# Performance work log

Hardware: AMD Instinct MI355X
Metric: run time of the kernel (lower is better)

Reference implementation:

```python
import jax
import jax.numpy as jnp
from jax import lax
import numpy as np

D_MODEL = 1024
BATCH = 2
SEQ = 8192
DEPTH = 4

GRID_W = 64
CTX_LEN = 256
EPS = 1e-6

POOL_WIDTH = 512
POOL_WINDOWS = (2, 4, 8, 16)
POOL_GROUP = POOL_WIDTH // len(POOL_WINDOWS)

HY_WIDTH = 512
HY_EMB = 33
HY_BANDS = (HY_EMB - 1) // 2
HY_FILTER_HIDDEN = 64

MLA_HEADS = 8
QK_NOPE = 64
QK_ROPE = 32
QK_DIM = QK_NOPE + QK_ROPE
V_HEAD = 64
Q_LORA = 384
KV_LORA = 256
MLA_SCALE = QK_DIM ** -0.5
ROPE_BASE = 10000.0
Q_BLOCK = 128

D_FF = 4 * D_MODEL
N_BRANCH = 3
N_MOD = 6

OFF_POOL = 0
OFF_HY = OFF_POOL + POOL_WIDTH
OFF_Q = OFF_HY + 3 * HY_WIDTH
OFF_KV = OFF_Q + Q_LORA
OFF_GATE = OFF_KV + KV_LORA + QK_ROPE
D_IN = OFF_GATE + N_BRANCH * D_MODEL


def rmsnorm(x, g):
    xf = x.astype(jnp.float32)
    y = xf * lax.rsqrt(jnp.mean(xf * xf, axis=-1, keepdims=True) + EPS)
    return (y * g.astype(jnp.float32)).astype(x.dtype)


def axial_rope_tables(n_rows):
    f32 = jnp.float32
    rows = jnp.repeat(jnp.arange(n_rows, dtype=f32), GRID_W)
    cols = jnp.tile(jnp.arange(GRID_W, dtype=f32), n_rows)
    half = QK_ROPE // 2
    inv = ROPE_BASE ** (-jnp.arange(0, half, 2, dtype=f32) / half)
    ar = rows[:, None] * inv
    ac = cols[:, None] * inv
    ang = jnp.concatenate([ar, ar, ac, ac], axis=-1)
    return jnp.cos(ang), jnp.sin(ang)


def apply_axial_rope(x, cos, sin):
    q = QK_ROPE // 4
    rot = jnp.concatenate([-x[..., q:2 * q], x[..., :q], -x[..., 3 * q:], x[..., 2 * q:3 * q]], axis=-1)
    return x * cos.astype(x.dtype) + rot * sin.astype(x.dtype)


def pool_mixer(p, w_group, scale):
    f32 = jnp.float32
    b_, L, _ = p.shape
    pf = p.astype(f32)
    cs = jnp.concatenate([jnp.zeros((b_, 1, POOL_WIDTH), f32), jnp.cumsum(pf, axis=1)], axis=1)
    t = jnp.arange(L)
    outs = []
    for gi, w in enumerate(POOL_WINDOWS):
        lo = jnp.clip(t - w // 2, 0, L)
        hi = jnp.clip(t + w // 2, 0, L)
        sl = slice(gi * POOL_GROUP, (gi + 1) * POOL_GROUP)
        csg = cs[:, :, sl]
        mean = (jnp.take(csg, hi, axis=1) - jnp.take(csg, lo, axis=1)) / (hi - lo).astype(f32)[None, :, None]
        outs.append(mean - pf[:, :, sl])
    u = jnp.stack(outs, axis=2).astype(p.dtype)
    u = jnp.einsum('blgc,gcd->blgd', u, w_group).reshape(b_, L, POOL_WIDTH)
    return u * scale


def short_conv(u, w, b):
    up = jnp.pad(u, ((0, 0), (1, 1), (0, 0)))
    return up[:, :-2] * w[0] + up[:, 1:-1] * w[1] + up[:, 2:] * w[2] + b


def hyena_filter(L, w1, b1, freq1, w2, b2, freq2, w3, decay):
    f32 = jnp.float32
    t = jnp.linspace(0.0, 1.0, L, dtype=f32)[:, None]
    omega = 2.0 * np.pi * jnp.arange(L, dtype=f32)[:, None] / L
    bands = jnp.linspace(1e-4, HY_BANDS - 1, HY_BANDS, dtype=f32)[None, :]
    z = jnp.concatenate([t, jnp.cos(omega * bands), -jnp.sin(omega * bands)], axis=-1)
    hid = jnp.sin(freq1.astype(f32) * (z @ w1.astype(f32) + b1.astype(f32)))
    hid = jnp.sin(freq2.astype(f32) * (hid @ w2.astype(f32) + b2.astype(f32)))
    h = (hid @ w3.astype(f32)).reshape(L, 2, HY_WIDTH)
    h = h * jnp.exp(-t[:, :, None] * jnp.abs(decay.astype(f32)))
    h_fwd, h_bwd = h[:, 0], h[1:, 1]
    l1 = jnp.sum(jnp.abs(h_fwd), axis=0) + jnp.sum(jnp.abs(h_bwd), axis=0)
    filt = jnp.concatenate([h_fwd, jnp.zeros((1, HY_WIDTH), f32), h_bwd[::-1]], axis=0)
    return filt / l1


def long_conv(u, filt):
    L = u.shape[1]
    u_f = jnp.fft.rfft(u.astype(jnp.float32), n=2 * L, axis=1)
    f_f = jnp.fft.rfft(filt, n=2 * L, axis=0)
    y = jnp.fft.irfft(u_f * f_f[None], n=2 * L, axis=1)[:, :L]
    return y.astype(u.dtype)


def hyena_mixer(u, lp):
    L = u.shape[1]
    x0, x1, v = jnp.split(short_conv(u, lp['hy_conv_w'], lp['hy_conv_b']), 3, axis=-1)
    filt = hyena_filter(L, lp['hy_f_w1'], lp['hy_f_b1'], lp['hy_f_freq1'], lp['hy_f_w2'],
                        lp['hy_f_b2'], lp['hy_f_freq2'], lp['hy_f_w3'], lp['hy_decay'])
    zv = v * x1
    return x0 * (long_conv(zv, filt) + zv * lp['hy_bias'])


def mla_query(c_q, q_norm_g, w_uq, cos, sin):
    b_, L, _ = c_q.shape
    q = (rmsnorm(c_q, q_norm_g) @ w_uq).reshape(b_, L, MLA_HEADS, QK_DIM)
    if cos is None:
        return q
    q_pe = apply_axial_rope(q[..., QK_NOPE:], cos[None, :, None, :], sin[None, :, None, :])
    return jnp.concatenate([q[..., :QK_NOPE], q_pe], axis=-1)


def mla_kv(c_kv, kv_norm_g, w_ukv, cos, sin):
    b_, L, _ = c_kv.shape
    kv = (rmsnorm(c_kv[..., :KV_LORA], kv_norm_g) @ w_ukv).reshape(b_, L, MLA_HEADS, QK_NOPE + V_HEAD)
    k_nope, v = kv[..., :QK_NOPE], kv[..., QK_NOPE:]
    k_pe = c_kv[..., KV_LORA:]
    if cos is not None:
        k_pe = apply_axial_rope(k_pe, cos[None], sin[None])
    k_pe = jnp.broadcast_to(k_pe[:, :, None, :], (b_, L, MLA_HEADS, QK_ROPE))
    return jnp.concatenate([k_nope, k_pe], axis=-1), v


def attend(q, k, v):
    s = jnp.einsum('bqhd,bkhd->bhqk', q, k).astype(jnp.float32) * MLA_SCALE
    p = jax.nn.softmax(s, axis=-1).astype(v.dtype)
    return jnp.einsum('bhqk,bkhd->bqhd', p, v)


def blocked_attend(q, k, v):
    b_, L, H, dk = q.shape
    qb = q.reshape(b_, L // Q_BLOCK, Q_BLOCK, H, dk).transpose(1, 0, 2, 3, 4)
    ob = lax.map(lambda qi: attend(qi, k, v), qb)
    return ob.transpose(1, 0, 2, 3, 4).reshape(b_, L, H, V_HEAD)


def token_mix(proj, k_ctx, v_ctx, lp, cos, sin):
    b_, L, _ = proj.shape
    ga, gb, gc = jnp.split(jax.nn.sigmoid(proj[..., OFF_GATE:]), N_BRANCH, axis=-1)
    a = pool_mixer(proj[..., OFF_POOL:OFF_HY], lp['pool_w'], lp['pool_scale']) @ lp['pool_out']
    b = hyena_mixer(proj[..., OFF_HY:OFF_Q], lp) @ lp['hy_out']
    q = mla_query(proj[..., OFF_Q:OFF_KV], lp['q_norm_g'], lp['w_uq'], cos, sin)
    if cos is None:
        o = attend(q, k_ctx, v_ctx)
    else:
        k_lat, v_lat = mla_kv(proj[..., OFF_KV:OFF_GATE], lp['kv_norm_g'], lp['w_ukv'], cos, sin)
        o = blocked_attend(q, jnp.concatenate([k_ctx, k_lat], axis=1), jnp.concatenate([v_ctx, v_lat], axis=1))
    cm = o.reshape(b_, L, MLA_HEADS * V_HEAD) @ lp['w_o']
    return (ga * a + gb * b + gc * cm) @ lp['w_out']


def sq_relu_mlp(x, w1, w2):
    return jnp.square(jax.nn.relu(x @ w1)) @ w2


def setup_inputs(seed: int = 0) -> dict:
    key = jax.random.key(seed)
    ks = iter(jax.random.split(key, 40))
    f32 = jnp.float32

    def nrm(shape, s):
        return jax.random.normal(next(ks), shape, f32) * s

    def gain(shape):
        return 1.0 + nrm(shape, 0.02)

    L_ = DEPTH
    return {
        'x': nrm((BATCH, SEQ, D_MODEL), 1.0),
        'c': nrm((BATCH, D_MODEL), 1.0),
        'ctx': nrm((BATCH, CTX_LEN, D_MODEL), 1.0),
        'c_ctx': nrm((D_MODEL,), 1.0),
        'w_mod': nrm((L_, D_MODEL, N_MOD * D_MODEL), 0.5 * D_MODEL ** -0.5),
        'b_mod': nrm((L_, N_MOD * D_MODEL), 0.02),
        'norm1_g': gain((L_, D_MODEL)),
        'norm2_g': gain((L_, D_MODEL)),
        'w_in': nrm((L_, D_MODEL, D_IN), D_MODEL ** -0.5),
        'pool_w': nrm((L_, len(POOL_WINDOWS), POOL_GROUP, POOL_GROUP), POOL_GROUP ** -0.5),
        'pool_scale': 1.0 + nrm((L_, POOL_WIDTH), 0.1),
        'pool_out': nrm((L_, POOL_WIDTH, D_MODEL), POOL_WIDTH ** -0.5),
        'hy_conv_w': nrm((L_, 3, 3 * HY_WIDTH), 3 ** -0.5),
        'hy_conv_b': nrm((L_, 3 * HY_WIDTH), 0.02),
        'hy_f_w1': nrm((L_, HY_EMB, HY_FILTER_HIDDEN), HY_EMB ** -0.5),
        'hy_f_b1': nrm((L_, HY_FILTER_HIDDEN), 0.1),
        'hy_f_freq1': 1.0 + nrm((L_, HY_FILTER_HIDDEN), 0.1),
        'hy_f_w2': nrm((L_, HY_FILTER_HIDDEN, HY_FILTER_HIDDEN), HY_FILTER_HIDDEN ** -0.5),
        'hy_f_b2': nrm((L_, HY_FILTER_HIDDEN), 0.1),
        'hy_f_freq2': 1.0 + nrm((L_, HY_FILTER_HIDDEN), 0.1),
        'hy_f_w3': nrm((L_, HY_FILTER_HIDDEN, 2 * HY_WIDTH), HY_FILTER_HIDDEN ** -0.5),
        'hy_decay': jax.random.uniform(next(ks), (L_, 2, HY_WIDTH), f32, 3.0, 15.0),
        'hy_bias': nrm((L_, HY_WIDTH), 0.5),
        'hy_out': nrm((L_, HY_WIDTH, D_MODEL), HY_WIDTH ** -0.5),
        'q_norm_g': gain((L_, Q_LORA)),
        'w_uq': nrm((L_, Q_LORA, MLA_HEADS * QK_DIM), Q_LORA ** -0.5),
        'kv_norm_g': gain((L_, KV_LORA)),
        'w_ukv': nrm((L_, KV_LORA, MLA_HEADS * (QK_NOPE + V_HEAD)), KV_LORA ** -0.5),
        'w_o': nrm((L_, MLA_HEADS * V_HEAD, D_MODEL), (MLA_HEADS * V_HEAD) ** -0.5),
        'w_out': nrm((L_, D_MODEL, D_MODEL), D_MODEL ** -0.5),
        'w_ff1': nrm((L_, D_MODEL, D_FF), D_MODEL ** -0.5),
        'w_ff2': nrm((L_, D_FF, D_MODEL), D_FF ** -0.5),
        'final_g': gain((D_MODEL,)),
    }


def reference(x, c, ctx, c_ctx, w_mod, b_mod, norm1_g, norm2_g, w_in, pool_w, pool_scale, pool_out,
              hy_conv_w, hy_conv_b, hy_f_w1, hy_f_b1, hy_f_freq1, hy_f_w2, hy_f_b2, hy_f_freq2, hy_f_w3,
              hy_decay, hy_bias, hy_out, q_norm_g, w_uq, kv_norm_g, w_ukv, w_o, w_out, w_ff1, w_ff2,
              final_g):
    ROWS = x.shape[1] // GRID_W
    cos, sin = axial_rope_tables(ROWS)
    s_lat = jax.nn.silu(c)
    s_ctx = jax.nn.silu(c_ctx)
    h, hc = x, ctx
    for l in range(DEPTH):
        lp = {
            'pool_w': pool_w[l], 'pool_scale': pool_scale[l], 'pool_out': pool_out[l],
            'hy_conv_w': hy_conv_w[l], 'hy_conv_b': hy_conv_b[l],
            'hy_f_w1': hy_f_w1[l], 'hy_f_b1': hy_f_b1[l], 'hy_f_freq1': hy_f_freq1[l],
            'hy_f_w2': hy_f_w2[l], 'hy_f_b2': hy_f_b2[l], 'hy_f_freq2': hy_f_freq2[l],
            'hy_f_w3': hy_f_w3[l], 'hy_decay': hy_decay[l], 'hy_bias': hy_bias[l], 'hy_out': hy_out[l],
            'q_norm_g': q_norm_g[l], 'w_uq': w_uq[l], 'kv_norm_g': kv_norm_g[l], 'w_ukv': w_ukv[l],
            'w_o': w_o[l], 'w_out': w_out[l],
        }
        last = l == DEPTH - 1
        sh1, sc1, g1, sh2, sc2, g2 = jnp.split((s_lat @ w_mod[l] + b_mod[l])[:, None, :], N_MOD, axis=-1)
        mod_c = s_ctx @ w_mod[l] + b_mod[l]
        sh1c, sc1c = mod_c[:D_MODEL], mod_c[D_MODEL:2 * D_MODEL]
        xn = rmsnorm(h, norm1_g[l]) * (1 + sc1) + sh1
        xnc = rmsnorm(hc, norm1_g[l]) * (1 + sc1c) + sh1c
        if last:
            proj_c = None
            ckv_c = xnc @ w_in[l][:, OFF_KV:OFF_GATE]
# ... rest of the reference not shown
```

## Files before the change

### kernel.hip

```cpp
#include <hip/hip_runtime.h>
#include <hip/hip_cooperative_groups.h>
#include <cstdio>
namespace cg = cooperative_groups;

typedef unsigned short u16;
using bf16x8 = __attribute__((ext_vector_type(8))) short;
using f32x4 = __attribute__((ext_vector_type(4))) float;
using f32x16 = __attribute__((ext_vector_type(16))) float;

constexpr int D = 1024, SEQ = 8192, CTX = 256, SP = 8448, MROWS = 16896, NMT = 66;
constexpr int DIN = 5792, DINP = 5888, DFF = 4096;
constexpr int OFF_HY = 512, OFF_Q = 2048, OFF_KV = 2432, OFF_GATE = 2720;
constexpr int NT = 512;
constexpr float EPS = 1e-6f;

constexpr size_t WS_H = 0;
constexpr size_t WS_PROJ = WS_H + (size_t)MROWS * D * 4;
constexpr size_t WS_U = WS_PROJ + (size_t)MROWS * DINP * 2;
constexpr size_t WS_Y = WS_U + (size_t)MROWS * 512 * 2;
constexpr size_t WS_O = WS_Y + (size_t)MROWS * 512 * 2;
constexpr size_t WS_Q = WS_O + (size_t)MROWS * 512 * 2;
constexpr size_t WS_K = WS_Q + (size_t)16 * SP * 96 * 2;
constexpr size_t WS_VT = WS_K + (size_t)16 * SP * 96 * 2;
constexpr size_t WS_ZV = WS_VT + (size_t)16 * 64 * SP * 2;
// ... 617 lines not shown
      }
    }
  }
}

__device__ __forceinline__ void final_norm(const Ctx& p) {
  const int tidx = tid_l(), lane = tidx & 63, gw = blockIdx.x * 8 + (tidx >> 6), ngw = gridDim.x * 8;
  const float* h = (const float*)(p.ws + WS_H);
  const float* gain = pin(p, 32);
  for (int r0 = gw; r0 < 2 * SEQ; r0 += ngw) {
    int b = r0 >> 13, t = r0 & 8191, m = b * SP + CTX + t;
    const float4* hr = (const float4*)(h + (size_t)m * D) + lane;
    float4 v[4];
    float ss = 0.f;
#pragma unroll
    for (int j = 0; j < 4; ++j) { v[j] = hr[64 * j]; ss += v[j].x * v[j].x + v[j].y * v[j].y + v[j].z * v[j].z + v[j].w * v[j].w; }
    ss = wave_sum(ss);
    float r = rsqrtf(ss * (1.f / D) + EPS);
    float4* o = (float4*)(p.out + (size_t)r0 * D) + lane;
#pragma unroll
    for (int j = 0; j < 4; ++j) {
      float4 g = *(const float4*)(gain + lane * 4 + 256 * j);
      o[64 * j] = make_float4(v[j].x * r * g.x, v[j].y * r * g.y, v[j].z * r * g.z, v[j].w * r * g.w);
    }
  }
}

__device__ __forceinline__ void premix_task(const Ctx& p, int l, int task, char* smem) {
  const int tid = tid_l(), lane = tid & 63, wid = tid >> 6;
  const int part = task / 264, tile64 = task - part * 264;
  const int m0 = tile64 * 64, b = m0 / SP, pos0 = m0 - b * SP;
  const bool isctx = pos0 < CTX;
  const int s0 = isctx ? 0 : CTX, L = isctx ? CTX : SEQ, t0 = pos0 - s0;
  const size_t mb = (size_t)b * SP + s0;
  const u16* proj = (const u16*)(p.ws + WS_PROJ);
  if (part == 0) {
    u16* P = (u16*)smem;
#pragma unroll
    for (int i = tid; i < 80 * 64; i += NT) {
      int r = i >> 6, ch = i & 63, t = t0 - 8 + r;
      uint4 v = make_uint4(0, 0, 0, 0);
      if (t >= 0 && t < L) v = *(const uint4*)(proj + (mb + t) * DINP + ch * 8);
      *(uint4*)(P + r * 512 + ch * 8) = v;
    }
    __syncthreads();
    const int c = tid, g = c >> 7, hw = 1 << g;
    u16* U = (u16*)(p.ws + WS_U);
    float s = 0.f;
    for (int q = -hw; q < hw; ++q) s += bf2f(P[(8 + q) * 512 + c]);
#pragma unroll 4
    for (int tt = 0; tt < 64; ++tt) {
      int t = t0 + tt, lo = max(t - hw, 0), hi = min(t + hw, L);
      float u = s / (float)(hi - lo) - bf2f(P[(tt + 8) * 512 + c]);
      U[(mb + t) * 512 + c] = f2bf(u);
      s += bf2f(P[(tt + 8 + hw) * 512 + c]) - bf2f(P[(tt + 8 - hw) * 512 + c]);
    }
    __syncthreads();
  } else if (part <= 4) {
    const int ch0 = (part - 1) * 128;
    constexpr int PITCH = 136;
    u16* X = (u16*)smem;
    float* T = (float*)(smem + 3 * 66 * PITCH * 2 + 64);
#pragma unroll
    for (int ii = 0; ii < 7; ++ii) {
      const int i = tid + ii * NT;
      if (i >= 3 * 66 * 16) break;
      int pr = i / (66 * 16), rem = i - pr * 66 * 16, r = rem >> 4, ch = rem & 15, t = t0 - 1 + r;
      uint4 v = make_uint4(0, 0, 0, 0);
      if (t >= 0 && t < L) v = *(const uint4*)(proj + (mb + t) * DINP + OFF_HY + pr * 512 + ch0 + ch * 8);
      *(uint4*)(X + (pr * 66 + r) * PITCH + ch * 8) = v;
    }
    __syncthreads();
    const float* cw = pin(p, 12) + l * 3 * 1536;
    const float* cb = pin(p, 13) + l * 1536;
    {
      const int c = tid & 127, tq = tid >> 7, col = ch0 + c;
      const float w00 = cw[col], w01 = cw[1536 + col], w02 = cw[3072 + col], b0 = cb[col];
      const float w10 = cw[512 + col], w11 = cw[1536 + 512 + col], w12 = cw[3072 + 512 + col], b1 = cb[512 + col];
      const float w20 = cw[1024 + col], w21 = cw[1536 + 1024 + col], w22 = cw[3072 + 1024 + col], b2 = cb[1024 + col];
      const u16* X0 = X, *X1 = X + 66 * PITCH, *XV = X + 2 * 66 * PITCH;
      u16* Y = (u16*)(p.ws + WS_Y);
#pragma unroll 4
      for (int tt = tq * 16; tt < tq * 16 + 16; ++tt) {
        float x0 = w00 * bf2f(X0[tt * PITCH + c]) + w01 * bf2f(X0[(tt + 1) * PITCH + c]) + w02 * bf2f(X0[(tt + 2) * PITCH + c]) + b0;
        float x1 = w10 * bf2f(X1[tt * PITCH + c]) + w11 * bf2f(X1[(tt + 1) * PITCH + c]) + w12 * bf2f(X1[(tt + 2) * PITCH + c]) + b1;
        float vv = w20 * bf2f(XV[tt * PITCH + c]) + w21 * bf2f(XV[(tt + 1) * PITCH + c]) + w22 * bf2f(XV[(tt + 2) * PITCH + c]) + b2;
        Y[(mb + t0 + tt) * 512 + col] = f2bf(x0);
        T[c * 65 + tt] = x1 * vv;
      }
    }
    __syncthreads();
    {
      float* ZV = (float*)(p.ws + WS_ZV);
#pragma unroll 4
      for (int cc = 0; cc < 16; ++cc) {
        int c = wid * 16 + cc;
        ZV[((size_t)(ch0 + c) * SP + pos0 + lane) * 2 + b] = T[c * 65 + lane];
      }
    }
    __syncthreads();
  } else {
    u16* projw = (u16*)(p.ws + WS_PROJ);
    const float* qg = pin(p, 24) + l * 384;
    const float* kg = pin(p, 26) + l * 256;
    const float2* rope = (const float2*)(p.ws + WS_ROPE);
    u16* Kb = (u16*)(p.ws + WS_K);
#pragma unroll 2
    for (int rr = 0; rr < 8; ++rr) {
      int tt = wid * 8 + rr, pos = pos0 + tt;
      u16* row = projw + ((size_t)b * SP + pos) * DINP;
      unsigned* q32 = (unsigned*)(row + OFF_Q);
      unsigned* k32 = (unsigned*)(row + OFF_KV);
      unsigned v[3], w[2];
      float ss = 0.f, s2 = 0.f;
#pragma unroll
      for (int j = 0; j < 3; ++j) v[j] = q32[lane + 64 * j];
#pragma unroll
      for (int j = 0; j < 2; ++j) w[j] = k32[lane + 64 * j];
      const int rd = lane & 31;
      float val = bf2f(row[OFF_KV + 256 + rd]);
#pragma unroll
      for (int j = 0; j < 3; ++j) { float a = bf2f(v[j] & 0xffff), c2 = bf2f(v[j] >> 16); ss += a * a + c2 * c2; }
#pragma unroll
      for (int j = 0; j < 2; ++j) { float a = bf2f(w[j] & 0xffff), c2 = bf2f(w[j] >> 16); s2 += a * a + c2 * c2; }
      ss = wave_sum(ss);
      s2 = wave_sum(s2);
      float r = rsqrtf(ss * (1.f / 384.f) + EPS), r2 = rsqrtf(s2 * (1.f / 256.f) + EPS);
#pragma unroll
      for (int j = 0; j < 3; ++j) {
        int n = (lane + 64 * j) * 2;
        q32[lane + 64 * j] = pk2(bf2f(v[j] & 0xffff) * r * qg[n], bf2f(v[j] >> 16) * r * qg[n + 1]);
      }
#pragma unroll
      for (int j = 0; j < 2; ++j) {
        int n = (lane + 64 * j) * 2;
        k32[lane + 64 * j] = pk2(bf2f(w[j] & 0xffff) * r2 * kg[n], bf2f(w[j] >> 16) * r2 * kg[n + 1]);
      }
      float partner = shx(val, 8);
      if (!isctx) {
        int t = pos - CTX, idx = (rd < 16) ? (t >> 6) : (t & 63);
        float2 cs = rope[idx * 8 + (rd & 7)];
        float sgn = (rd & 8) ? 1.f : -1.f;
        val = val * cs.x + sgn * partner * cs.y;
      }
      if (lane < 32) {
        u16 o = f2bf(val);
#pragma unroll
        for (int hd = 0; hd < 8; ++hd) Kb[((size_t)(b * 8 + hd) * SP + pos) * 96 + 64 + rd] = o;
      }
    }
  }
}

__device__ __forceinline__ void bf_fwd(float2* X, int base, int q, float2 w1) {
  float2 w2 = cmul(w1, w1), w3 = cmul(w2, w1);
  float2 a0 = X[base], a1 = X[base + q], a2 = X[base + 2 * q], a3 = X[base + 3 * q];
  float2 s02 = make_float2(a0.x + a2.x, a0.y + a2.y), d02 = make_float2(a0.x - a2.x, a0.y - a2.y);
  float2 s13 = make_float2(a1.x + a3.x, a1.y + a3.y), d13 = make_float2(a1.x - a3.x, a1.y - a3.y);
  X[base] = make_float2(s02.x + s13.x, s02.y + s13.y);
  X[base + q] = cmul(make_float2(d02.x + d13.y, d02.y - d13.x), w1);
  X[base + 2 * q] = cmul(make_float2(s02.x - s13.x, s02.y - s13.y), w2);
  X[base + 3 * q] = cmul(make_float2(d02.x - d13.y, d02.y + d13.x), w3);
}
__device__ __forceinline__ void bf_inv(float2* X, int base, int q, float2 w1) {
  w1.y = -w1.y;
  float2 w2 = cmul(w1, w1), w3 = cmul(w2, w1);
  float2 b0 = X[base], c1 = cmul(X[base + q], w1), c2 = cmul(X[base + 2 * q], w2), c3 = cmul(X[base + 3 * q], w3);
  float2 s02 = make_float2(b0.x + c2.x, b0.y + c2.y), d02 = make_float2(b0.x - c2.x, b0.y - c2.y);
  float2 s13 = make_float2(c1.x + c3.x, c1.y + c3.y), d13 = make_float2(c1.x - c3.x, c1.y - c3.y);
  X[base] = make_float2(s02.x + s13.x, s02.y + s13.y);
  X[base + q] = make_float2(d02.x - d13.y, d02.y + d13.x);
  X[base + 2 * q] = make_float2(s02.x - s13.x, s02.y - s13.y);
  X[base + 3 * q] = make_float2(d02.x + d13.y, d02.y - d13.x);
}
template <bool INV>
__device__ __forceinline__ void fft_pass(float2* X, const float2* __restrict__ tw, int lq, int tid) {
  const int q = 1 << lq, sh = 12 - lq;
  if (lq == 12) {
    float2 w[8];
#pragma unroll
    for (int b8 = 0; b8 < 8; ++b8) w[b8] = tw[b8 * NT + tid];
#pragma unroll
    for (int b8 = 0; b8 < 8; ++b8) { int u = b8 * NT + tid; if (INV) bf_inv(X, u, q, w[b8]); else bf_fwd(X, u, q, w[b8]); }
  } else if (lq == 10) {
    float2 wA = tw[tid << 2], wB = tw[(512 + tid) << 2];
#pragma unroll 2
    for (int b8 = 0; b8 < 8; ++b8) {
      int u = b8 * NT + tid, j = u & 1023, base = ((u >> 10) << 12) + j;
      float2 w = (b8 & 1) ? wB : wA;
      if (INV) bf_inv(X, base, q, w); else bf_fwd(X, base, q, w);
    }
  } else {
    const int j = tid & (q - 1);
    float2 w = tw[j << sh];
#pragma unroll 2
    for (int b8 = 0; b8 < 8; ++b8) {
      int u = b8 * NT + tid, base = ((u >> lq) << (lq + 2)) + j;
      if (INV) bf_inv(X, base, q, w); else bf_fwd(X, base, q, w);
    }
  }
  __syncthreads();
}
__device__ __forceinline__ void fft_dif(float2* X, const float2* __restrict__ tw) {
  const int tid = tid_l();
  for (int lq = 12; lq >= 0; lq -= 2) fft_pass<false>(X, tw, lq, tid);
}
__device__ __forceinline__ void fft_dit_inv(float2* X, const float2* __restrict__ tw) {
  const int tid = tid_l();
  for (int lq = 0; lq <= 12; lq += 2) fft_pass<true>(X, tw, lq, tid);
}
__device__ __forceinline__ float block_sum(float v, float* red) {
  v = wave_sum(v);
  __syncthreads();
  { const int tb = tid_l(); if ((tb & 63) == 0) red[tb >> 6] = v; }
  __syncthreads();
  float s = red[0] + red[1] + red[2] + red[3] + red[4] + red[5] + red[6] + red[7];
  __syncthreads();
  return s;
}

__device__ __forceinline__ void fft_task(const Ctx& p, int l, int c, char* smem) {
  float2* X = (float2*)smem;
  float* aux = (float*)(smem + AUX_OFF);
  float* red = aux + 128;
  const int tid = tid_l();
  const float2* tw = (const float2*)(p.ws + WS_TW);
  const float* w3 = pin(p, 20) + (size_t)l * 64 * 1024;
  if (tid < 64) { aux[tid] = w3[tid * 1024 + c]; aux[64 + tid] = w3[tid * 1024 + 512 + c]; }
  __syncthreads();
  const float dF = fabsf(pin(p, 21)[(l * 2 + 0) * 512 + c]), dB = fabsf(pin(p, 21)[(l * 2 + 1) * 512 + c]);
  const float bias = pin(p, 22)[l * 512 + c];
  float2* zp = (float2*)(p.ws + WS_ZV) + (size_t)c * SP;
  float l1 = 0.f;
  {
    const u16* ff = (const u16*)((const char*)p.out + WO_FILT) + (size_t)c * 8192 + tid;
    const u16* fb = ff + (size_t)512 * 8192;
    u16 rf[16], rb[16];
#pragma unroll
    for (int i = 0; i < 16; ++i) { rf[i] = ff[i * NT]; rb[i] = fb[i * NT]; }
#pragma unroll
    for (int i = 0; i < 16; ++i) {
      int t = i * NT + tid;
      float tl = (float)t * (1.f / 8191.f);
      float hf = bf2f(rf[i]) * expf(-tl * dF);
      float hb = bf2f(rb[i]) * expf(-tl * dB);
      X[t] = make_float2(hf, 0.f);
      if (t >= 1) { X[16384 - t] = make_float2(hb, 0.f); l1 += fabsf(hf) + fabsf(hb); }
      else { X[8192] = make_float2(0.f, 0.f); l1 += fabsf(hf); }
    }
  }
  float l1tot = block_sum(l1, red);
  fft_dif(X, tw);
  float2 F[32];
  {
    float s = 1.f / (l1tot * 16384.f);
#pragma unroll
    for (int i = 0; i < 32; ++i) { float2 v = X[i * NT + tid]; F[i] = make_float2(v.x * s, v.y * s); }
  }
  __syncthreads();
#pragma unroll 8
  for (int i = 0; i < 16; ++i) {
    int t = i * NT + tid;
    X[t] = zp[CTX + t];
    X[8192 + t] = make_float2(0.f, 0.f);
  }
  __syncthreads();
  fft_dif(X, tw);
#pragma unroll
  for (int i = 0; i < 32; ++i) { int idx = i * NT + tid; X[idx] = cmul(X[idx], F[i]); }
  __syncthreads();
  fft_dit_inv(X, tw);
  {
    float2 zz[16];
#pragma unroll
    for (int i = 0; i < 16; ++i) zz[i] = zp[CTX + i * NT + tid];
#pragma unroll
    for (int i = 0; i < 16; ++i) {
      int t = i * NT + tid;
      float2 y = X[t];
      zp[CTX + t] = make_float2(y.x + bias * zz[i].x, y.y + bias * zz[i].y);
    }
  }
  __syncthreads();
  {
    float* hFc = (float*)smem;
    float* hBc = hFc + 256;
    float2* zc = (float2*)(hBc + 256);
    float l1c = 0.f;
    if (tid < 256) {
      int t = tid;
      const float* hc = (const float*)(p.ws + WS_HID2C) + (size_t)l * 64 * 256 + t;
      float hf = 0.f, hb = 0.f;
#pragma unroll 16
      for (int k = 0; k < 64; ++k) { float v = hc[k * 256]; hf += v * aux[k]; hb += v * aux[64 + k]; }
      float tl = (float)t * (1.f / 255.f);
      hf *= expf(-tl * dF);
      hb *= expf(-tl * dB);
      hFc[t] = hf;
      hBc[t] = hb;
      l1c = fabsf(hf) + (t >= 1 ? fabsf(hb) : 0.f);
      zc[t] = zp[t];
    }
    float l1ct = block_sum(l1c, red);
    const int bb = tid >> 8, t = tid & 255;
    float acc = 0.f;
    for (int s = 0; s < 256; ++s) {
      float kf = (s <= t) ? hFc[t - s] : hBc[s - t];
      float2 z = zc[s];
      acc += kf * (bb ? z.y : z.x);
    }
    float2 z = zc[t];
    ((float*)zp)[t * 2 + bb] = acc / l1ct + bias * (bb ? z.y : z.x);
    __syncthreads();
  }
}

constexpr int AT_KP = 208, AT_VP = 136, AT_STAGE = 64 * AT_KP + 64 * AT_VP;
__device__ __forceinline__ void attn_task(const Ctx& p, int bh, int qb, char* smem) {
  const int tid = tid_l(), wid = tid >> 6, lane = tid & 63, r = lane & 31, hh = lane >> 5;
  const u16* Qp = (const u16*)(p.ws + WS_Q) + ((size_t)bh * SP + qb * 256) * 96;
  const u16* Kp = (const u16*)(p.ws + WS_K) + (size_t)bh * SP * 96;
  const u16* Vp = (const u16*)(p.ws + WS_VT) + (size_t)bh * 64 * SP;
  const int nkt = (qb == 0) ? 4 : 132;
  bf16x8 qf[6];
#pragma unroll
  for (int ks = 0; ks < 6; ++ks) qf[ks] = *(const bf16x8*)(Qp + (size_t)(wid * 32 + r) * 96 + ks * 16 + hh * 8);
  f32x16 o0, o1;
#pragma unroll
  for (int i = 0; i < 16; ++i) { o0[i] = 0.f; o1[i] = 0.f; }
  float mrun = 0.f, lrun = 0.f;
  const u16* src[3];
  int dst[3], kstep[3];
#pragma unroll
  for (int i = 0; i < 3; ++i) {
    int ch = tid + i * NT;
    if (ch < 768) { int row = ch / 12, cc = ch - row * 12; src[i] = Kp + (size_t)row * 96 + cc * 8; dst[i] = row * AT_KP + cc * 16; kstep[i] = 64 * 96; }
    else { int v = ch - 768, row = (v >> 3) & 63, cc = v & 7; src[i] = Vp + (size_t)row * SP + cc * 8; dst[i] = 64 * AT_KP + row * AT_VP + cc * 16; kstep[i] = 64; }
  }
  const bool has3 = tid < 256;
  uint4 st[3];
#define AT_LOAD(t)                                                                                   \
  do {                                                                                               \
    st[0] = *(const uint4*)(src[0] + (size_t)(t) * kstep[0]);                                        \
    st[1] = *(const uint4*)(src[1] + (size_t)(t) * kstep[1]);                                        \
    if (has3) st[2] = *(const uint4*)(src[2] + (size_t)(t) * kstep[2]);                              \
  } while (0)
#define AT_WRITE1(i, base)                                                                           \
  do {                                                                                               \
    uint2* d_ = (uint2*)((base) + dst[i]);                                                           \
    d_[0] = make_uint2(st[i].x, st[i].y);                                                            \
    d_[1] = make_uint2(st[i].z, st[i].w);                                                            \
  } while (0)
#define AT_WRITE(buf)                                                                                \
  do {                                                                                               \
    char* base_ = smem + (buf) * AT_STAGE;                                                           \
    AT_WRITE1(0, base_); AT_WRITE1(1, base_);                                                        \
    if (has3) AT_WRITE1(2, base_);                                                                   \
  } while (0)
  AT_LOAD(0);
  AT_WRITE(0);
  __syncthreads();
  for (int t = 0; t < nkt; ++t) {
    const int cur = t & 1;
    if (t + 1 < nkt) AT_LOAD(t + 1);
    const char* Ks = smem + cur * AT_STAGE;
    const char* Vs = Ks + 64 * AT_KP;
    f32x16 s0, s1;
    {
      const float nm = -mrun;
#pragma unroll
      for (int i = 0; i < 16; ++i) { s0[i] = nm; s1[i] = nm; }
    }
#pragma unroll
    for (int ks = 0; ks < 6; ++ks) {
      bf16x8 a0 = *(const bf16x8*)(Ks + r * AT_KP + ks * 32 + hh * 16);
      bf16x8 a1 = *(const bf16x8*)(Ks + (32 + r) * AT_KP + ks * 32 + hh * 16);
      s0 = __builtin_amdgcn_mfma_f32_32x32x16_bf16(a0, qf[ks], s0, 0, 0, 0);
      s1 = __builtin_amdgcn_mfma_f32_32x32x16_bf16(a1, qf[ks], s1, 0, 0, 0);
    }
    float mx = fmaxf(s0[0], s1[0]);
#pragma unroll
    for (int i = 1; i < 16; ++i) mx = fmaxf(mx, fmaxf(s0[i], s1[i]));
    mx = fmaxf(mx, shx(mx, 32));
    if (__any(mx > 8.f)) {
      const float delta = mx > 8.f ? mx : 0.f;
      const float alpha = __builtin_amdgcn_exp2f(-delta);
      mrun += delta;
      lrun *= alpha;
#pragma unroll
      for (int i = 0; i < 16; ++i) { s0[i] -= delta; s1[i] -= delta; o0[i] *= alpha; o1[i] *= alpha; }
    }
    float ps = 0.f;
#pragma unroll
    for (int i = 0; i < 16; ++i) { s0[i] = __builtin_amdgcn_exp2f(s0[i]); s1[i] = __builtin_amdgcn_exp2f(s1[i]); ps += s0[i] + s1[i]; }
    lrun += ps;
#pragma unroll
    for (int kb = 0; kb < 2; ++kb) {
#pragma unroll
      for (int sI = 0; sI < 2; ++sI) {
        union { bf16x8 v; unsigned u[4]; } pu;
#pragma unroll
        for (int j = 0; j < 4; ++j) pu.u[j] = kb == 0 ? pk2(s0[8 * sI + 2 * j], s0[8 * sI + 2 * j + 1]) : pk2(s1[8 * sI + 2 * j], s1[8 * sI + 2 * j + 1]);
        const bf16x8 pf = pu.v;
        const int koff = (kb * 32 + 16 * sI + 4 * hh) * 2;
        union { bf16x8 v; uint2 h2[2]; } va, vb;
        va.h2[0] = *(const uint2*)(Vs + r * AT_VP + koff);
        va.h2[1] = *(const uint2*)(Vs + r * AT_VP + koff + 16);
        vb.h2[0] = *(const uint2*)(Vs + (32 + r) * AT_VP + koff);
        vb.h2[1] = *(const uint2*)(Vs + (32 + r) * AT_VP + koff + 16);
        o0 = __builtin_amdgcn_mfma_f32_32x32x16_bf16(va.v, pf, o0, 0, 0, 0);
        o1 = __builtin_amdgcn_mfma_f32_32x32x16_bf16(vb.v, pf, o1, 0, 0, 0);
      }
    }
    if (t + 1 < nkt) AT_WRITE(cur ^ 1);
    __syncthreads();
  }
  const float ltot = lrun + shx(lrun, 32);
  const float inv = 1.f / ltot;
  const int b = bh >> 3, head = bh & 7;
  u16* Op = (u16*)(p.ws + WS_O) + ((size_t)b * SP + qb * 256 + wid * 32 + r) * 512 + head * 64;
#pragma unroll
  for (int g = 0; g < 4; ++g) {
    uint2 w0, w1;
    w0.x = pk2(o0[4 * g] * inv, o0[4 * g + 1] * inv);
    w0.y = pk2(o0[4 * g + 2] * inv, o0[4 * g + 3] * inv);
    w1.x = pk2(o1[4 * g] * inv, o1[4 * g + 1] * inv);
    w1.y = pk2(o1[4 * g + 2] * inv, o1[4 * g + 3] * inv);
    *(uint2*)(Op + 8 * g + 4 * hh) = w0;
    *(uint2*)(Op + 32 + 8 * g + 4 * hh) = w1;
  }
#undef AT_LOAD
#undef AT_WRITE
#undef AT_WRITE1
}

__device__ __forceinline__ void hypost_task(const Ctx& p, int task, char* smem) {
  const int tid = tid_l(), lane = tid & 63, wid = tid >> 6;
  const int tile64 = task >> 1, ch0 = (task & 1) * 256;
  const int m0 = tile64 * 64, b = m0 / SP, pos0 = m0 - b * SP;
  float* T = (float*)smem;
  const float* ZV = (const float*)(p.ws + WS_ZV);
#pragma unroll 8
  for (int cc = 0; cc < 32; ++cc) {
    int c = wid * 32 + cc;
    T[c * 65 + lane] = ZV[((size_t)(ch0 + c) * SP + pos0 + lane) * 2 + b];
  }
  __syncthreads();
  u16* Y = (u16*)(p.ws + WS_Y);
  const int c = tid & 255, th = tid >> 8;
  u16* yp = Y + (size_t)(m0 + th * 32) * 512 + ch0 + c;
  u16 yv[32];
#pragma unroll
  for (int i = 0; i < 32; ++i) yv[i] = yp[(size_t)i * 512];
#pragma unroll
  for (int i = 0; i < 32; ++i) yp[(size_t)i * 512] = f2bf(bf2f(yv[i]) * T[c * 65 + th * 32 + i]);
  __syncthreads();
}

#ifndef PHMASK
#define PHMASK 0xFFFF
#endif
#define PHON(k) (((PHMASK) >> (k)) & 1)
constexpr int NPH = 1 + 4 * 10 + 1;
__global__ void __launch_bounds__(NT, 2) mega(Params prm) {
  __shared__ __attribute__((aligned(1024))) char smem[LDS_BYTES];
  cg::grid_group grid = cg::this_grid();
  const int bid = blockIdx.x, nb = gridDim.x;
  {
    unsigned long long* it = (unsigned long long*)(smem + AUX_OFF + 6144);
    if (threadIdx.x < 33) it[threadIdx.x] = (unsigned long long)prm.in[threadIdx.x];
    __syncthreads();
  }
  if (prm.ph_lo == 0) {
    Ctx p;
    p.intab = (const unsigned long long*)(smem + AUX_OFF + 6144);
    p.ws = prm.ws;
    p.out = prm.out;
    const int bid = blockIdx.x, nb = gridDim.x;
      if (PHON(10)) {
      p0_misc(p);
      for (int t = bid; t < 192; t += nb) p0_mod_task(p, t, smem);
      for (int t = bid; t < 528; t += nb) p0_hid_task(p, t, smem);
      for (int t = bid; t < 128; t += nb) { const int w = (t + 64) & 127; wpe_task(p, w >> 5, w & 31, smem); }
      }
  }
  unsigned nbar = 0;
  for (int ph = prm.ph_lo; ph < prm.ph_hi; ++ph) {
    Ctx p;
    p.intab = (const unsigned long long*)(smem + AUX_OFF + 6144);
    p.ws = prm.ws;
    p.out = prm.out;
    asm volatile("" : "+s"(p.ws), "+s"(p.out));
    float* modall = (float*)(p.ws + WS_MOD);
    u16* proj = (u16*)(p.ws + WS_PROJ);
    u16* xn = (u16*)(p.ws + WS_U);
    char* wo = (char*)p.out;
    if (ph == 0) {
    } else if (ph == NPH - 1) {
      if (PHON(11)) final_norm(p);
    } else {
      const int l = (ph - 1) / 10, sp = (ph - 1) % 10;
      const float* modl = modall + (size_t)l * 3 * 6144;
      GD* tab = (GD*)(smem + AUX_OFF + 4096);
      int ng = 0, nN0 = 0, nN1 = 0, nsplit = 1;
      bool seq = false;
      const float* gate = modl;
      if (sp == 0 && PHON(0)) {
        wt_phase(p, l, smem);
        norm_rows(p, pin(p, 6) + l * 1024, modl, 0, 1, xn);
      } else if (sp == 1 && PHON(1)) {
        if (threadIdx.x == 0) tab[0] = GD{xn, 1024, (const u16*)(wo + WO_IN), 1024, 1024, 23, EM_PROJ, 1};
        ng = 1; nN0 = 23;
      } else if (sp == 2 && PHON(2)) {
        for (int t = bid; t < 264 * 6; t += nb) premix_task(p, l, t, smem);
        {
          Epi ef{EM_FILT, p.ws, gate, nullptr, (u16*)(wo + WO_FILT)};
          const u16* hA = (const u16*)(p.ws + WS_HID2) + (size_t)l * 8192 * 64;
          const u16* wB = (const u16*)(p.ws + WS_W3T) + (size_t)l * 1024 * 64;
#pragma unroll 1
          for (int t = nb - 1 - bid; t < 128; t += nb) gemm_tile(hA, 64, wB, 64, 64, (t >> 2) * 256, (t & 3) * 256, smem, ef);
        }
      } else if (sp == 3 && PHON(3)) {
        for (int t = bid; t < 512; t += nb) fft_task(p, l, t, smem);
        if (threadIdx.x == 0) {
          tab[0] = GD{proj + OFF_Q, DINP, (const u16*)(wo + WO_UQ), 384, 384, 3, EM_Q, 1};
          tab[1] = GD{proj + OFF_KV, DINP, (const u16*)(wo + WO_UKV), 256, 256, 4, EM_KV, 1};
        }
        ng = 2; nN0 = 3; nN1 = 4;
        for (int i = tid_l(); i < 1024; i += NT) ((float2*)(smem + 131072))[i] = ((const float2*)(p.ws + WS_ROPE))[i];
      } else if (sp == 4 && PHON(4)) {
        for (int t = bid; t < 528; t += nb) {
          int bh, qb;
          if (t < 512) { int rnd = t >> 8, w = t & 255; bh = (w & 7) + 8 * rnd; qb = 1 + (w >> 3); }
          else { bh = t - 512; qb = 0; }
          attn_task(p, bh, qb, smem);
        }
        for (int t = bid; t < 528; t += nb) hypost_task(p, t, smem);
      } else if (sp == 5 && PHON(5)) {
        for (int t = bid; t < 8 * 68; t += nb) {
          const int x = t & 7, g = t >> 3, pm = (g >> 2) * 8 + x;
          if (pm < 132) mix_tile(p, l, pm, g & 3, smem);
        }
      } else if (sp == 6 && PHON(6)) {
        if (threadIdx.x == 0) tab[0] = GD{(const u16*)(p.ws + WS_ZV), 1024, (const u16*)(wo + WO_OUT), 1024, 1024, 4, EM_RESID, 4};
        ng = 1; nN0 = 4; nsplit = 4;
        gate = modl + 2 * 1024;
      } else if (sp == 7 && PHON(7)) {
        norm_rows(p, pin(p, 7) + l * 1024, modl, 3, 4, xn);
      } else if (sp == 8 && PHON(8)) {
        if (threadIdx.x == 0) tab[0] = GD{xn, 1024, (const u16*)(wo + WO_FF1), 1024, 1024, 16, EM_SQRELU, 1};
        ng = 1; nN0 = 16;
      } else if (sp == 9 && PHON(9)) {
        if (threadIdx.x == 0) tab[0] = GD{proj, DFF, (const u16*)(wo + WO_FF2), 4096, 4096, 4, EM_RESID, 8};
        ng = 1; nN0 = 4; nsplit = 8;
        gate = modl + 5 * 1024;
      }
      if (ng > 0) {
        __syncthreads();
        const int nt0 = (nsplit > 1) ? (64 * nN0 + 2 * nN0 * nsplit) : NMT * nN0, ntot = seq ? nt0 : nt0 + NMT * nN1;
        const int nseq = seq ? ng : 1;
        const int nitems = ((ntot - bid + nb - 1) / nb) * nseq;
#pragma unroll 1
        for (int it = 0; it < nitems; ++it) {
          int t = bid + (it / nseq) * nb, gi = it % nseq, tt = t;
          if (!seq && t >= nt0) { gi = 1; tt = t - nt0; }
// ... 61 lines not shown
```

Measured before the change: 7.948 ms.

## Swizzle FFT shared-memory indices, cache twiddles, and defer softmax rescale in attention

The FFT task now uses an XOR swizzle on shared-memory indices, which is meant to cut LDS bank conflicts in the radix-4 passes. The passes are specialised per stage as templates, and twiddles are preloaded into registers once per task instead of being read from global memory every pass. In the attention loop, the max-before-exp step is replaced by exponentiating first and rescaling lazily afterwards, with a power-of-two shift applied when the exponentiated values exceed 256. This splits the S0/S1 softmax and PV MFMAs so they can overlap. The deferred rescale risks larger intermediate values and changes where bf16 rounding happens.

```diff
diff --git a/kernel.hip b/kernel.hip
--- a/kernel.hip
+++ b/kernel.hip
@@ -793,62 +793,74 @@
   }
 }
 
+__device__ __forceinline__ int xi(int i) { const int h = i >> 5; return i ^ (((h & 3) * 5) | ((h & 2) << 3)); }
 __device__ __forceinline__ void bf_fwd(float2* X, int base, int q, float2 w1) {
   float2 w2 = cmul(w1, w1), w3 = cmul(w2, w1);
-  float2 a0 = X[base], a1 = X[base + q], a2 = X[base + 2 * q], a3 = X[base + 3 * q];
+  const int i0 = xi(base), i1 = xi(base + q), i2 = xi(base + 2 * q), i3 = xi(base + 3 * q);
+  float2 a0 = X[i0], a1 = X[i1], a2 = X[i2], a3 = X[i3];
   float2 s02 = make_float2(a0.x + a2.x, a0.y + a2.y), d02 = make_float2(a0.x - a2.x, a0.y - a2.y);
   float2 s13 = make_float2(a1.x + a3.x, a1.y + a3.y), d13 = make_float2(a1.x - a3.x, a1.y - a3.y);
-  X[base] = make_float2(s02.x + s13.x, s02.y + s13.y);
-  X[base + q] = cmul(make_float2(d02.x + d13.y, d02.y - d13.x), w1);
-  X[base + 2 * q] = cmul(make_float2(s02.x - s13.x, s02.y - s13.y), w2);
-  X[base + 3 * q] = cmul(make_float2(d02.x - d13.y, d02.y + d13.x), w3);
+  X[i0] = make_float2(s02.x + s13.x, s02.y + s13.y);
+  X[i1] = cmul(make_float2(d02.x + d13.y, d02.y - d13.x), w1);
+  X[i2] = cmul(make_float2(s02.x - s13.x, s02.y - s13.y), w2);
+  X[i3] = cmul(make_float2(d02.x - d13.y, d02.y + d13.x), w3);
 }
 __device__ __forceinline__ void bf_inv(float2* X, int base, int q, float2 w1) {
   w1.y = -w1.y;
   float2 w2 = cmul(w1, w1), w3 = cmul(w2, w1);
-  float2 b0 = X[base], c1 = cmul(X[base + q], w1), c2 = cmul(X[base + 2 * q], w2), c3 = cmul(X[base + 3 * q], w3);
+  const int i0 = xi(base), i1 = xi(base + q), i2 = xi(base + 2 * q), i3 = xi(base + 3 * q);
+  float2 b0 = X[i0], c1 = cmul(X[i1], w1), c2 = cmul(X[i2], w2), c3 = cmul(X[i3], w3);
   float2 s02 = make_float2(b0.x + c2.x, b0.y + c2.y), d02 = make_float2(b0.x - c2.x, b0.y - c2.y);
   float2 s13 = make_float2(c1.x + c3.x, c1.y + c3.y), d13 = make_float2(c1.x - c3.x, c1.y - c3.y);
-  X[base] = make_float2(s02.x + s13.x, s02.y + s13.y);
-  X[base + q] = make_float2(d02.x - d13.y, d02.y + d13.x);
-  X[base + 2 * q] = make_float2(s02.x - s13.x, s02.y - s13.y);
-  X[base + 3 * q] = make_float2(d02.x + d13.y, d02.y - d13.x);
-}
-template <bool INV>
-__device__ __forceinline__ void fft_pass(float2* X, const float2* __restrict__ tw, int lq, int tid) {
-  const int q = 1 << lq, sh = 12 - lq;
-  if (lq == 12) {
+  X[i0] = make_float2(s02.x + s13.x, s02.y + s13.y);
+  X[i1] = make_float2(d02.x - d13.y, d02.y + d13.x);
+  X[i2] = make_float2(s02.x - s13.x, s02.y - s13.y);
+  X[i3] = make_float2(d02.x + d13.y, d02.y - d13.x);
+}
+template <bool INV, int LQ>
+__device__ __forceinline__ void fft_pass(float2* X, const float2* __restrict__ tw, const float2 (&twr)[6], int tid) {
+  constexpr int q = 1 << LQ;
+  if (LQ == 12) {
     float2 w[8];
 #pragma unroll
     for (int b8 = 0; b8 < 8; ++b8) w[b8] = tw[b8 * NT + tid];
 #pragma unroll
     for (int b8 = 0; b8 < 8; ++b8) { int u = b8 * NT + tid; if (INV) bf_inv(X, u, q, w[b8]); else bf_fwd(X, u, q, w[b8]); }
-  } else if (lq == 10) {
-    float2 wA = tw[tid << 2], wB = tw[(512 + tid) << 2];
+  } else if (LQ == 10) {
 #pragma unroll 2
     for (int b8 = 0; b8 < 8; ++b8) {
       int u = b8 * NT + tid, j = u & 1023, base = ((u >> 10) << 12) + j;
-      float2 w = (b8 & 1) ? wB : wA;
+      float2 w = (b8 & 1) ? twr[1] : twr[0];
       if (INV) bf_inv(X, base, q, w); else bf_fwd(X, base, q, w);
     }
   } else {
     const int j = tid & (q - 1);
-    float2 w = tw[j << sh];
+    const float2 w = (LQ == 0) ? make_float2(1.f, 0.f) : twr[2 + (8 - LQ) / 2];
 #pragma unroll 2
     for (int b8 = 0; b8 < 8; ++b8) {
-      int u = b8 * NT + tid, base = ((u >> lq) << (lq + 2)) + j;
+      int u = b8 * NT + tid, base = ((u >> LQ) << (LQ + 2)) + j;
       if (INV) bf_inv(X, base, q, w); else bf_fwd(X, base, q, w);
     }
   }
   __syncthreads();
 }
-__device__ __forceinline__ void fft_dif(float2* X, const float2* __restrict__ tw) {
+__device__ __forceinline__ void fft_load_tw(const float2* __restrict__ tw, int tid, float2 (&twr)[6]) {
+  twr[0] = tw[tid << 2];
+  twr[1] = tw[(512 + tid) << 2];
+  twr[2] = tw[(tid & 255) << 4];
+  twr[3] = tw[(tid & 63) << 6];
+  twr[4] = tw[(tid & 15) << 8];
+  twr[5] = tw[(tid & 3) << 10];
+}
+__device__ __forceinline__ void fft_dif(float2* X, const float2* __restrict__ tw, const float2 (&twr)[6]) {
   const int tid = tid_l();
-  for (int lq = 12; lq >= 0; lq -= 2) fft_pass<false>(X, tw, lq, tid);
-}
-__device__ __forceinline__ void fft_dit_inv(float2* X, const float2* __restrict__ tw) {
+  fft_pass<false, 12>(X, tw, twr, tid); fft_pass<false, 10>(X, tw, twr, tid); fft_pass<false, 8>(X, tw, twr, tid); fft_pass<false, 6>(X, tw, twr, tid);
+  fft_pass<false, 4>(X, tw, twr, tid); fft_pass<false, 2>(X, tw, twr, tid); fft_pass<false, 0>(X, tw, twr, tid);
+}
+__device__ __forceinline__ void fft_dit_inv(float2* X, const float2* __restrict__ tw, const float2 (&twr)[6]) {
   const int tid = tid_l();
-  for (int lq = 0; lq <= 12; lq += 2) fft_pass<true>(X, tw, lq, tid);
+  fft_pass<true, 0>(X, tw, twr, tid); fft_pass<true, 2>(X, tw, twr, tid); fft_pass<true, 4>(X, tw, twr, tid); fft_pass<true, 6>(X, tw, twr, tid);
+  fft_pass<true, 8>(X, tw, twr, tid); fft_pass<true, 10>(X, tw, twr, tid); fft_pass<true, 12>(X, tw, twr, tid);
 }
 __device__ __forceinline__ float block_sum(float v, float* red) {
   v = wave_sum(v);
@@ -866,6 +878,8 @@
   float* red = aux + 128;
   const int tid = tid_l();
   const float2* tw = (const float2*)(p.ws + WS_TW);
+  float2 twr[6];
+  fft_load_tw(tw, tid, twr);
   const float* w3 = pin(p, 20) + (size_t)l * 64 * 1024;
   if (tid < 64) { aux[tid] = w3[tid * 1024 + c]; aux[64 + tid] = w3[tid * 1024 + 512 + c]; }
   __syncthreads();
@@ -885,32 +899,32 @@
       float tl = (float)t * (1.f / 8191.f);
       float hf = bf2f(rf[i]) * expf(-tl * dF);
       float hb = bf2f(rb[i]) * expf(-tl * dB);
-      X[t] = make_float2(hf, 0.f);
-      if (t >= 1) { X[16384 - t] = make_float2(hb, 0.f); l1 += fabsf(hf) + fabsf(hb); }
-      else { X[8192] = make_float2(0.f, 0.f); l1 += fabsf(hf); }
+      X[xi(t)] = make_float2(hf, 0.f);
+      if (t >= 1) { X[xi(16384 - t)] = make_float2(hb, 0.f); l1 += fabsf(hf) + fabsf(hb); }
+      else { X[xi(8192)] = make_float2(0.f, 0.f); l1 += fabsf(hf); }
     }
   }
   float l1tot = block_sum(l1, red);
-  fft_dif(X, tw);
+  fft_dif(X, tw, twr);
   float2 F[32];
   {
     float s = 1.f / (l1tot * 16384.f);
 #pragma unroll
-    for (int i = 0; i < 32; ++i) { float2 v = X[i * NT + tid]; F[i] = make_float2(v.x * s, v.y * s); }
+    for (int i = 0; i < 32; ++i) { float2 v = X[xi(i * NT + tid)]; F[i] = make_float2(v.x * s, v.y * s); }
   }
   __syncthreads();
 #pragma unroll 8
   for (int i = 0; i < 16; ++i) {
     int t = i * NT + tid;
-    X[t] = zp[CTX + t];
-    X[8192 + t] = make_float2(0.f, 0.f);
-  }
-  __syncthreads();
-  fft_dif(X, tw);
-#pragma unroll
-  for (int i = 0; i < 32; ++i) { int idx = i * NT + tid; X[idx] = cmul(X[idx], F[i]); }
-  __syncthreads();
-  fft_dit_inv(X, tw);
+    X[xi(t)] = zp[CTX + t];
+    X[xi(8192 + t)] = make_float2(0.f, 0.f);
+  }
+  __syncthreads();
+  fft_dif(X, tw, twr);
+#pragma unroll
+  for (int i = 0; i < 32; ++i) { int idx = xi(i * NT + tid); X[idx] = cmul(X[idx], F[i]); }
+  __syncthreads();
+  fft_dit_inv(X, tw, twr);
   {
     float2 zz[16];
 #pragma unroll
@@ -918,7 +932,7 @@
 #pragma unroll
     for (int i = 0; i < 16; ++i) {
       int t = i * NT + tid;
-      float2 y = X[t];
+      float2 y = X[xi(t)];
       zp[CTX + t] = make_float2(y.x + bias * zz[i].x, y.y + bias * zz[i].y);
     }
   }
@@ -1015,43 +1029,55 @@
 #pragma unroll
     for (int ks = 0; ks < 6; ++ks) {
       bf16x8 a0 = *(const bf16x8*)(Ks + r * AT_KP + ks * 32 + hh * 16);
+      s0 = __builtin_amdgcn_mfma_f32_32x32x16_bf16(a0, qf[ks], s0, 0, 0, 0);
+    }
+#pragma unroll
+    for (int ks = 0; ks < 6; ++ks) {
       bf16x8 a1 = *(const bf16x8*)(Ks + (32 + r) * AT_KP + ks * 32 + hh * 16);
-      s0 = __builtin_amdgcn_mfma_f32_32x32x16_bf16(a0, qf[ks], s0, 0, 0, 0);
       s1 = __builtin_amdgcn_mfma_f32_32x32x16_bf16(a1, qf[ks], s1, 0, 0, 0);
     }
-    float mx = fmaxf(s0[0], s1[0]);
-#pragma unroll
-    for (int i = 1; i < 16; ++i) mx = fmaxf(mx, fmaxf(s0[i], s1[i]));
-    mx = fmaxf(mx, shx(mx, 32));
-    if (__any(mx > 8.f)) {
-      const float delta = mx > 8.f ? mx : 0.f;
+    float ps = 0.f, pmx = 0.f;
+#pragma unroll
+    for (int i = 0; i < 16; ++i) { s0[i] = __builtin_amdgcn_exp2f(s0[i]); ps += s0[i]; pmx = fmaxf(pmx, s0[i]); }
+#pragma unroll
+    for (int sI = 0; sI < 2; ++sI) {
+      union { bf16x8 v; unsigned u[4]; } pu;
+#pragma unroll
+      for (int j = 0; j < 4; ++j) pu.u[j] = pk2(s0[8 * sI + 2 * j], s0[8 * sI + 2 * j + 1]);
+      const int koff = (16 * sI + 4 * hh) * 2;
+      union { bf16x8 v; uint2 h2[2]; } va, vb;
+      va.h2[0] = *(const uint2*)(Vs + r * AT_VP + koff);
+      va.h2[1] = *(const uint2*)(Vs + r * AT_VP + koff + 16);
+      vb.h2[0] = *(const uint2*)(Vs + (32 + r) * AT_VP + koff);
+      vb.h2[1] = *(const uint2*)(Vs + (32 + r) * AT_VP + koff + 16);
+      o0 = __builtin_amdgcn_mfma_f32_32x32x16_bf16(va.v, pu.v, o0, 0, 0, 0);
+      o1 = __builtin_amdgcn_mfma_f32_32x32x16_bf16(vb.v, pu.v, o1, 0, 0, 0);
+    }
+#pragma unroll
+    for (int i = 0; i < 16; ++i) { s1[i] = __builtin_amdgcn_exp2f(s1[i]); ps += s1[i]; pmx = fmaxf(pmx, s1[i]); }
+#pragma unroll
+    for (int sI = 0; sI < 2; ++sI) {
+      union { bf16x8 v; unsigned u[4]; } pu;
+#pragma unroll
+      for (int j = 0; j < 4; ++j) pu.u[j] = pk2(s1[8 * sI + 2 * j], s1[8 * sI + 2 * j + 1]);
+      const int koff = (32 + 16 * sI + 4 * hh) * 2;
+      union { bf16x8 v; uint2 h2[2]; } va, vb;
+      va.h2[0] = *(const uint2*)(Vs + r * AT_VP + koff);
+      va.h2[1] = *(const uint2*)(Vs + r * AT_VP + koff + 16);
+      vb.h2[0] = *(const uint2*)(Vs + (32 + r) * AT_VP + koff);
+      vb.h2[1] = *(const uint2*)(Vs + (32 + r) * AT_VP + koff + 16);
+      o0 = __builtin_amdgcn_mfma_f32_32x32x16_bf16(va.v, pu.v, o0, 0, 0, 0);
+      o1 = __builtin_amdgcn_mfma_f32_32x32x16_bf16(vb.v, pu.v, o1, 0, 0, 0);
+    }
+    lrun += ps;
+    pmx = fmaxf(pmx, shx(pmx, 32));
+    if (__any(pmx > 256.f)) {
+      const float delta = pmx > 256.f ? ceilf(__log2f(pmx)) : 0.f;
       const float alpha = __builtin_amdgcn_exp2f(-delta);
       mrun += delta;
       lrun *= alpha;
 #pragma unroll
-      for (int i = 0; i < 16; ++i) { s0[i] -= delta; s1[i] -= delta; o0[i] *= alpha; o1[i] *= alpha; }
-    }
-    float ps = 0.f;
-#pragma unroll
-    for (int i = 0; i < 16; ++i) { s0[i] = __builtin_amdgcn_exp2f(s0[i]); s1[i] = __builtin_amdgcn_exp2f(s1[i]); ps += s0[i] + s1[i]; }
-    lrun += ps;
-#pragma unroll
-    for (int kb = 0; kb < 2; ++kb) {
-#pragma unroll
-      for (int sI = 0; sI < 2; ++sI) {
-        union { bf16x8 v; unsigned u[4]; } pu;
-#pragma unroll
-        for (int j = 0; j < 4; ++j) pu.u[j] = kb == 0 ? pk2(s0[8 * sI + 2 * j], s0[8 * sI + 2 * j + 1]) : pk2(s1[8 * sI + 2 * j], s1[8 * sI + 2 * j + 1]);
-        const bf16x8 pf = pu.v;
-        const int koff = (kb * 32 + 16 * sI + 4 * hh) * 2;
-        union { bf16x8 v; uint2 h2[2]; } va, vb;
-        va.h2[0] = *(const uint2*)(Vs + r * AT_VP + koff);
-        va.h2[1] = *(const uint2*)(Vs + r * AT_VP + koff + 16);
-        vb.h2[0] = *(const uint2*)(Vs + (32 + r) * AT_VP + koff);
-        vb.h2[1] = *(const uint2*)(Vs + (32 + r) * AT_VP + koff + 16);
-        o0 = __builtin_amdgcn_mfma_f32_32x32x16_bf16(va.v, pf, o0, 0, 0, 0);
-        o1 = __builtin_amdgcn_mfma_f32_32x32x16_bf16(vb.v, pf, o1, 0, 0, 0);
-      }
+      for (int i = 0; i < 16; ++i) { o0[i] *= alpha; o1[i] *= alpha; }
     }
     if (t + 1 < nkt) AT_WRITE(cur ^ 1);
     __syncthreads();
```

Measured after the change: 7.709 ms. -3.0%, faster.
